# Kernel tuning notes

Measured on AMD Instinct MI355X. Metric: run time of the kernel, lower is better.

The kernel has to match this reference:

```python
import jax, jax.numpy as jnp
from jax import lax
import numpy as np

D_MODEL = 2048
BATCH = 4
SEQ = 4096
DEPTH = 4
DEC_BATCH = 8
DEC_SEQ = 16

CHUNK = 64
MA_HEADS = 8
MA_HEAD_DIM = 256
MA_WIDTH = MA_HEADS * MA_HEAD_DIM
CONV_W = 4
HB_HEADS = 16
HB_KEY_DIM = 128
HB_VAL_DIM = 128
HB_WIDTH = HB_HEADS * HB_KEY_DIM
HB_VWIDTH = HB_HEADS * HB_VAL_DIM
D_FF = 4 * D_MODEL
N_IN = 4 * MA_WIDTH + 2 * HB_WIDTH + 2 * HB_VWIDTH + 2 * D_MODEL + 2 * MA_HEADS
EPS = 1e-6
NEG = -1e30


def rmsnorm(x, g):
    xf = x.astype(jnp.float32)
    y = xf * lax.rsqrt(jnp.mean(xf * xf, axis=-1, keepdims=True) + EPS)
    return (y * g.astype(jnp.float32)).astype(x.dtype)


def head_rmsnorm(h, g):
    y = h * lax.rsqrt(jnp.mean(h * h, axis=-1, keepdims=True) + EPS)
    return y.reshape(h.shape[:2] + (-1,)) * g.astype(jnp.float32)


def to_chunks(a, L):
    B, T = a.shape[:2]
    return jnp.swapaxes(a.reshape((B, T // L, L) + a.shape[2:]), 0, 1)


def from_chunks(a):
    a = jnp.swapaxes(a, 0, 1)
    return a.reshape((a.shape[0], a.shape[1] * a.shape[2]) + a.shape[3:])


def causal_dwconv(buf, u, w, b):
    full = jnp.concatenate([buf.astype(jnp.float32), u], axis=1)
    T = u.shape[1]
    wf = w.astype(jnp.float32)
    y = b.astype(jnp.float32) + full[:, 0:T] * wf[0]
    for j in range(1, CONV_W):
        y = y + full[:, j:j + T] * wf[j]
    return y, full[:, -(CONV_W - 1):]


def mlstm_step(carry, inp):
    c_mat, n_vec, m_run = carry
    q, k, v, ig, lf = inp
    L = q.shape[1]
    mask = jnp.tril(jnp.ones((L, L), dtype=bool))
    b = jnp.swapaxes(jnp.cumsum(lf, axis=1), 1, 2)
    igt = jnp.swapaxes(ig, 1, 2)
    log_d = jnp.where(mask, b[..., :, None] - b[..., None, :] + igt[..., None, :], NEG)
    log_inter = b + m_run[..., None]
    m_t = jnp.maximum(log_inter, jnp.max(log_d, axis=-1))
    d = jnp.exp(log_d - m_t[..., None])
    w_inter = jnp.exp(log_inter - m_t)
    s = jnp.einsum('blhd,bshd->bhls', q, k) * d
    num = (jnp.einsum('bhls,bshv->blhv', s, v)
           + jnp.swapaxes(w_inter, 1, 2)[..., None] * jnp.einsum('blhd,bhdv->blhv', q, c_mat))
    qn = jnp.sum(s, axis=-1) + w_inter * jnp.einsum('blhd,bhd->bhl', q, n_vec)
    denom = jnp.maximum(jnp.abs(qn), jnp.exp(-m_t))
    h = num / jnp.swapaxes(denom, 1, 2)[..., None]
    w_last = jnp.swapaxes(d[..., -1, :], 1, 2)[..., None]
    decay = w_inter[..., -1]
    c_new = decay[..., None, None] * c_mat + jnp.einsum('bshd,bshv->bhdv', k * w_last, v)
    n_new = decay[..., None] * n_vec + jnp.sum(k * w_last, axis=1)
    return (c_new, n_new, m_t[..., -1]), h


def mlstm_scan(q, k, v, ig, lf, c0, n0, m0):
    L = min(CHUNK, q.shape[1])
    xs = (to_chunks(q, L), to_chunks(k, L), to_chunks(v, L), to_chunks(ig, L), to_chunks(lf, L))
    init = (c0.astype(jnp.float32), n0.astype(jnp.float32), m0.astype(jnp.float32))
    (c1, n1, m1), h = lax.scan(mlstm_step, init, xs)
    return from_chunks(h), c1, n1, m1


def hgrn_step(s_mat, inp):
    q, k, v, lf = inp
    L = q.shape[1]
    mask = jnp.tril(jnp.ones((L, L), dtype=bool))[:, :, None, None]
    b = jnp.cumsum(lf, axis=1)
    decay = jnp.exp(jnp.where(mask, b[:, :, None] - b[:, None, :], NEG))
    a = jnp.einsum('btshd,bshd->bhts', decay * q[:, :, None], k)
    o = jnp.einsum('bhts,bshv->bthv', a, v) + jnp.einsum('bthd,bhdv->bthv', q * jnp.exp(b), s_mat)
    b_last = b[:, -1]
    s_new = (jnp.exp(b_last)[..., None] * s_mat
             + jnp.einsum('bshd,bshv->bhdv', k * jnp.exp(b_last[:, None] - b), v))
    return s_new, o


def hgrn_scan(q, k, v, lf, s0):
    L = min(CHUNK, q.shape[1])
    xs = (to_chunks(q, L), to_chunks(k, L), to_chunks(v, L), to_chunks(lf, L))
    s1, o = lax.scan(hgrn_step, s0.astype(jnp.float32), xs)
    return from_chunks(o), s1


def mixer_block(h, conv_buf, c0, n0, m0, s0, lb, w_in, b_in, conv_w, conv_b,
                ma_norm, hb_norm, w_br_a, w_br_b, w_o):
    B, T, _ = h.shape
    dt = h.dtype
    z = (h @ w_in + b_in).astype(jnp.float32)
    cuts = [int(i) for i in np.cumsum([2 * MA_WIDTH, MA_WIDTH, MA_WIDTH, HB_WIDTH, HB_WIDTH,
                                      HB_VWIDTH, HB_VWIDTH, D_MODEL, D_MODEL, MA_HEADS])]
    qk_a, v_a, o_a, q_b, f_b, i_b, og_b, g_a, g_b, ig_a, fg_a = jnp.split(z, cuts, axis=-1)
    qk_a, new_buf = causal_dwconv(conv_buf, qk_a, conv_w, conv_b)
    q_a, k_a = jnp.split(jax.nn.silu(qk_a), 2, axis=-1)
    q_a = q_a.reshape(B, T, MA_HEADS, MA_HEAD_DIM)
    k_a = k_a.reshape(B, T, MA_HEADS, MA_HEAD_DIM) * (MA_HEAD_DIM ** -0.5)
    v_a = v_a.reshape(B, T, MA_HEADS, MA_HEAD_DIM)
    h_a, c1, n1, m1 = mlstm_scan(q_a, k_a, v_a, ig_a, jax.nn.log_sigmoid(fg_a), c0, n0, m0)
    y_a = head_rmsnorm(h_a, ma_norm) * jax.nn.sigmoid(o_a)
    lb = lb.astype(jnp.float32)
    f_gate = lb + (1.0 - lb) * jax.nn.sigmoid(f_b)
    log_f = jnp.log(f_gate)
    k_b = (1.0 - lb) * jax.nn.sigmoid(-f_b)
    q_b = jax.nn.silu(q_b)
    hshape = (B, T, HB_HEADS, HB_KEY_DIM)
    h_b, s1 = hgrn_scan(q_b.reshape(hshape), k_b.reshape(hshape),
                        i_b.reshape(B, T, HB_HEADS, HB_VAL_DIM), log_f.reshape(hshape), s0)
    y_b = head_rmsnorm(h_b, hb_norm) * jax.nn.sigmoid(og_b)
    merged = (jax.nn.sigmoid(g_a) * (y_a.astype(dt) @ w_br_a)
              + jax.nn.sigmoid(g_b) * (y_b.astype(dt) @ w_br_b))
    out = merged.astype(dt) @ w_o
    return out, new_buf, c1, n1, m1, s1


def trunk(x, c, conv_c, st_c, st_n, st_m, st_s, lb_all, ada_w, ada_b, norm1_g, norm2_g,
          w_in, b_in, conv_w, conv_b, ma_norm, hb_norm, w_br_a, w_br_b, w_o, w_up, w_down, final_g):
    cs = jax.nn.silu(c)
    bufs, cms, nvs, mrs, sms = [], [], [], [], []
    for l in range(DEPTH):
        mod = (cs @ ada_w[l] + ada_b[l])[:, None, :]
        sh1, sc1, g1, sh2, sc2, g2 = jnp.split(mod, 6, axis=-1)
        h = rmsnorm(x, norm1_g[l]) * (1 + sc1) + sh1
        out, buf, c1, n1, m1, s1 = mixer_block(h, conv_c[l], st_c[l], st_n[l], st_m[l], st_s[l], lb_all[l],
                                               w_in[l], b_in[l], conv_w[l], conv_b[l], ma_norm[l], hb_norm[l],
                                               w_br_a[l], w_br_b[l], w_o[l])
        x = x + (g1 * out).astype(x.dtype)
        h = rmsnorm(x, norm2_g[l]) * (1 + sc2) + sh2
        u = jnp.square(jax.nn.relu(h @ w_up[l]))
        x = x + (g2 * (u @ w_down[l])).astype(x.dtype)
        bufs.append(buf); cms.append(c1); nvs.append(n1); mrs.append(m1); sms.append(s1)
    y = rmsnorm(x, final_g)
    return y, jnp.stack(bufs), jnp.stack(cms), jnp.stack(nvs), jnp.stack(mrs), jnp.stack(sms)


def setup_inputs(seed: int = 0) -> dict:
    key = jax.random.key(seed)
    ks = jax.random.split(key, 32)
    f32 = jnp.float32

    def nrm(k, shape, s):
        return jax.random.normal(k, shape, f32) * s

    D = D_MODEL
    b_in = nrm(ks[13], (DEPTH, N_IN), 0.02)
    fg_off = jax.random.uniform(ks[14], (DEPTH, MA_HEADS), f32, minval=3.0, maxval=6.0)
    b_in = b_in.at[:, N_IN - MA_HEADS:].add(fg_off)
    return {
        'x_prompt': nrm(ks[0], (BATCH, SEQ, D), 1.0),
        'x_sample': nrm(ks[1], (DEC_BATCH, DEC_SEQ, D), 1.0),
        'cache_conv': nrm(ks[2], (DEPTH, DEC_BATCH, CONV_W - 1, 2 * MA_WIDTH), 1.0),
        'state_mlstm_C': nrm(ks[3], (DEPTH, DEC_BATCH, MA_HEADS, MA_HEAD_DIM, MA_HEAD_DIM), 0.1),
        'state_mlstm_n': nrm(ks[4], (DEPTH, DEC_BATCH, MA_HEADS, MA_HEAD_DIM), 0.1),
        'state_mlstm_m': nrm(ks[5], (DEPTH, DEC_BATCH, MA_HEADS), 1.0),
        'state_hgrn': nrm(ks[6], (DEPTH, DEC_BATCH, HB_HEADS, HB_KEY_DIM, HB_VAL_DIM), 0.3),
        'c_prompt': nrm(ks[7], (BATCH, D), 1.0),
        'c_sample': nrm(ks[8], (DEC_BATCH, D), 1.0),
        'ada_w': nrm(ks[9], (DEPTH, D, 6 * D), 0.5 * D ** -0.5),
        'ada_b': nrm(ks[10], (DEPTH, 6 * D), 0.02),
        'norm1_g': 1.0 + nrm(ks[11], (DEPTH, D), 0.02),
        'norm2_g': 1.0 + nrm(ks[12], (DEPTH, D), 0.02),
        'w_in': nrm(ks[15], (DEPTH, D, N_IN), D ** -0.5),
        'b_in': b_in,
        'conv_w': nrm(ks[16], (DEPTH, CONV_W, 2 * MA_WIDTH), 0.5),
        'conv_b': nrm(ks[17], (DEPTH, 2 * MA_WIDTH), 0.02),
        'ma_norm': 1.0 + nrm(ks[18], (DEPTH, MA_WIDTH), 0.02),
        'hgrn_lb_raw': nrm(ks[19], (DEPTH, HB_WIDTH), 1.0),
        'hb_norm': 1.0 + nrm(ks[20], (DEPTH, HB_VWIDTH), 0.02),
        'w_br_a': nrm(ks[21], (DEPTH, MA_WIDTH, D), MA_WIDTH ** -0.5),
        'w_br_b': nrm(ks[22], (DEPTH, HB_VWIDTH, D), HB_VWIDTH ** -0.5),
        'w_o': nrm(ks[23], (DEPTH, D, D), D ** -0.5),
        'w_up': nrm(ks[24], (DEPTH, D, D_FF), D ** -0.5),
        'w_down': nrm(ks[25], (DEPTH, D_FF, D), D_FF ** -0.5),
        'final_g': 1.0 + nrm(ks[26], (D,), 0.02),
    }


def reference(x_prompt, x_sample, cache_conv, state_mlstm_C, state_mlstm_n, state_mlstm_m, state_hgrn,
              c_prompt, c_sample, ada_w, ada_b, norm1_g, norm2_g, w_in, b_in, conv_w, conv_b, ma_norm,
              hgrn_lb_raw, hb_norm, w_br_a, w_br_b, w_o, w_up, w_down, final_g):
    lb_sm = jax.nn.softmax(hgrn_lb_raw.astype(jnp.float32), axis=0)
    lb_all = jnp.cumsum(lb_sm, axis=0) - lb_sm[0]
    weights = (ada_w, ada_b, norm1_g, norm2_g, w_in, b_in, conv_w, conv_b, ma_norm, hb_norm,
               w_br_a, w_br_b, w_o, w_up, w_down, final_g)
    bp = x_prompt.shape[0]
    f32 = jnp.float32
    z_conv = jnp.zeros((DEPTH, bp, CONV_W - 1, 2 * MA_WIDTH), f32)
    z_c = jnp.zeros((DEPTH, bp, MA_HEADS, MA_HEAD_DIM, MA_HEAD_DIM), f32)
    z_n = jnp.zeros((DEPTH, bp, MA_HEADS, MA_HEAD_DIM), f32)
    z_m = jnp.zeros((DEPTH, bp, MA_HEADS), f32)
    z_s = jnp.zeros((DEPTH, bp, HB_HEADS, HB_KEY_DIM, HB_VAL_DIM), f32)
    y_prompt, conv_p, c_p, n_p, m_p, s_p = trunk(x_prompt, c_prompt, z_conv, z_c, z_n, z_m, z_s,
                                                 lb_all, *weights)
    y_sample, conv_s, c_s, n_s, m_s, s_s = trunk(x_sample, c_sample, cache_conv, state_mlstm_C,
                                                 state_mlstm_n, state_mlstm_m, state_hgrn,
                                                 lb_all, *weights)
    return (y_prompt, y_sample, conv_p, c_p, n_p, m_p, s_p, conv_s, c_s, n_s, m_s, s_s)
```

## Files before the change

kernel.hip:

```cpp
#include <hip/hip_runtime.h>
#include <cstdio>
#include <cstdint>
#ifndef MK_PER_PHASE
#define MK_PER_PHASE 0
#endif
namespace pg8 {
#define PG8_LAS __attribute__((address_space(3)))
typedef unsigned short bf16_t;
typedef short bf16x8 __attribute__((ext_vector_type(8)));
typedef float f32x4 __attribute__((ext_vector_type(4)));
typedef unsigned u32x4 __attribute__((ext_vector_type(4)));
constexpr int BM = 256, BK = 64, HALF = 128, HTB = HALF * BK * 2  , STAGE_BYTES = 8 * HTB, NXCD = 8, WGM = 8;

__host__ __device__ __forceinline__ int lds_byte(int r, int c) { const int st = (r >> 4) * 2 + (c >> 5), rr = r & 15, cc = c & 31, ob = rr * 64 + cc * 2; return st * 1024 + (ob ^ (((ob >> 9) & 1) << 5)); }
__host__ __device__ __forceinline__ void stage_rc(int b, int& R, int& C) { const int st = b / 1024, sb = b % 1024, swz = sb ^ (((sb >> 9) & 1) << 5); R = (st >> 1) * 16 + swz / 64; C = (st & 1) * 32 + (swz % 64) / 2; }
__host__ __device__ __forceinline__ int perm32(int rho) { const int n = rho >> 4, i = rho & 15; return 8 * (i >> 2) + 4 * n + (i & 3); }

struct Unit { int pm, pn, k0, nt, half, narrow; };
struct Gemm { const bf16_t* A; const bf16_t* Bt; int M, N, K; };

struct StaticOrder {
    int nM, nN, nwg, G, c;
    __host__ __device__ void init(int M, int N, int G_, int c_) { nM = M / BM; nN = N / BM; nwg = nM * nN; G = G_; c = c_; }
    __host__ __device__ __forceinline__ bool next(int i, Unit& u) const {
// ... 312 lines not shown
}

constexpr size_t MiB = 1u << 20;
constexpr size_t WS_CTL = 0, CTL_ZERO_BYTES = 1 * MiB;
constexpr size_t WS_MOD = 1 * MiB;
constexpr size_t WS_LB = 4 * MiB;
constexpr size_t WS_BIN = 4 * MiB + 65536;
constexpr size_t WS_E1 = 5 * MiB, WS_E2 = 8 * MiB;
constexpr size_t WS_G = 11 * MiB;
constexpr size_t WS_W = 16 * MiB;
constexpr size_t W_WIN = 0, W_WBA = 81 * MiB, W_WBB = 89 * MiB, W_WO = 97 * MiB, W_WUP = 105 * MiB, W_WDN = 137 * MiB, W_LAYER = 169 * MiB;
constexpr size_t WS_X = 692 * MiB;
constexpr size_t WS_H = 822 * MiB;
constexpr size_t WS_Z = 887 * MiB;
constexpr size_t WS_QA = 1546 * MiB;
constexpr size_t WS_KA = 1611 * MiB;
constexpr size_t WS_QB = 1676 * MiB;
constexpr size_t WS_KB = 1741 * MiB;
constexpr size_t WS_HA = 1806 * MiB;
constexpr size_t WS_HB = 1936 * MiB;
constexpr size_t WS_GP = 2066 * MiB;
constexpr size_t WS_END = 2072 * MiB;
static_assert((size_t)NINP * D * 2 <= 81 * MiB && (size_t)MP * NINP * 2 <= (WS_QA - WS_Z) && (size_t)MP * D * 2 == 65 * MiB && WS_W + 4 * W_LAYER <= WS_X, "ws map");
constexpr int CW_BAR = 4096;

constexpr size_t O_YP = 0, O_YS = O_YP + (size_t)MPR * D, O_CONVP = O_YS + (size_t)MS * D, O_CP = O_CONVP + (size_t)DEPTH * NB * 3 * 4096,
    O_NP = O_CP + (size_t)DEPTH * NB * 8 * 65536, O_MP = O_NP + (size_t)DEPTH * NB * 8 * 256, O_SP = O_MP + (size_t)DEPTH * NB * 8,
    O_CONVS = O_SP + (size_t)DEPTH * NB * 16 * 16384, O_CS = O_CONVS + (size_t)DEPTH * NSB * 3 * 4096, O_NS = O_CS + (size_t)DEPTH * NSB * 8 * 65536,
    O_MS = O_NS + (size_t)DEPTH * NSB * 8 * 256, O_SS = O_MS + (size_t)DEPTH * NSB * 8, O_END = O_SS + (size_t)DEPTH * NSB * 16 * 16384;

constexpr int RING_OFF = 0, RING_BYTES = 131072;
constexpr int LDS_BYTES = 155648;
constexpr int MISC_OFF = LDS_BYTES - 256;
constexpr int SC_Q = 0, SC_K = 33792, SC_VT = 67584, SC_VW = 79104, SC_CT = 90624, SC_P = 132864, SC_H = 142080, SC_END = 151296;
constexpr int LQB = 528;
constexpr int LVB = 144;
constexpr int HS_Q = 0, HS_K = 17408, HS_VT = 34816, HS_ST = 44032, HS_P = 61440, HS_H = 70656;
constexpr int LHB = 272;
static_assert(SC_END <= MISC_OFF, "LDS map");

#define GAS __attribute__((address_space(1)))
#define LAS __attribute__((address_space(3)))
#define DI __device__ __forceinline__
typedef unsigned short bf16;
typedef float f32x4 __attribute__((ext_vector_type(4)));
typedef unsigned u32x2 __attribute__((ext_vector_type(2)));
// ... 94 lines not shown
    else if ((r -= I1) < I1) { W = in[21] + (size_t)l * D * D; WT = (bf16*)(wl + W_WBB); K = D; Nsrc = D; Npad = D; }
    else if ((r -= I1) < I1) { W = in[22] + (size_t)l * D * D; WT = (bf16*)(wl + W_WO); K = D; Nsrc = D; Npad = D; }
    else if ((r -= I1) < I4) { W = in[23] + (size_t)l * D * DFF; WT = (bf16*)(wl + W_WUP); K = D; Nsrc = DFF; Npad = DFF; }
    else { r -= I4; W = in[24] + (size_t)l * DFF * D; WT = (bf16*)(wl + W_WDN); K = DFF; Nsrc = D; Npad = D; }
    const int nblk = Npad / 64; t.W = W; t.WT = WT; t.K = K; t.Nsrc = Nsrc; t.k0 = 64 * (r / nblk); t.n0 = 64 * (r % nblk);
}
DI void p0_item_load(const TItem& t, int lane, f32x4 (&v)[16]) {
    const int nq = lane & 15, kr = lane >> 4, n = t.n0 + 4 * nq; const bool ok = n < t.Nsrc;
#pragma unroll
    for (int i = 0; i < 16; ++i) v[i] = ok ? *(const GAS f32x4*)(t.W + (size_t)(t.k0 + 4 * i + kr) * t.Nsrc + n) : (f32x4){0.f, 0.f, 0.f, 0.f};
}
DI void p0_item_store(const TItem& t, int lane, const f32x4 (&v)[16], LAS float* scr) {
    const int nq = lane & 15, kr = lane >> 4;
#pragma unroll
    for (int i = 0; i < 16; ++i) { LAS float* s = scr + (4 * i + kr) * 65 + 4 * nq; s[0] = v[i].x; s[1] = v[i].y; s[2] = v[i].z; s[3] = v[i].w; }
    LDS_WAIT(); asm volatile("" ::: "memory");
#pragma unroll
    for (int j = 0; j < 8; ++j) { const int pr = lane + 64 * j, nn = pr >> 3, c = pr & 7; const LAS float* s = scr + (8 * c) * 65 + nn;
        u32x4 o; o.x = cvtpk(s[0 * 65], s[1 * 65]); o.y = cvtpk(s[2 * 65], s[3 * 65]); o.z = cvtpk(s[4 * 65], s[5 * 65]); o.w = cvtpk(s[6 * 65], s[7 * 65]);
        *(GAS u32x4*)(t.WT + (size_t)(t.n0 + nn) * t.K + t.k0 + 8 * c) = o; }
    LDS_WAIT(); asm volatile("" ::: "memory");
}

DI void p0_convert_weights(const Ctx& F, int l0, int l1, int w, int nw) {
    LAS float* scr = (LAS float*)(F.lds + F.wave * 16640);
    constexpr int IL = 32 * (NINP / 64) + 3 * 32 * 32 + 32 * 128 + 128 * 32;
    const int first = l0 * IL, NIT = l1 * IL;
    f32x4 va[16], vb[16]; TItem ta, tb;
    int it = first + w;
    if (it < NIT) { p0_item_decode(F, it, ta); p0_item_load(ta, F.lane, va); }
    while (it < NIT) {
        const int itn = it + nw;
        if (itn < NIT) { p0_item_decode(F, itn, tb); p0_item_load(tb, F.lane, vb); }
        p0_item_store(ta, F.lane, va, scr);
        it = itn; if (it >= NIT) break;
        const int itn2 = it + nw;
        if (itn2 < NIT) { p0_item_decode(F, itn2, ta); p0_item_load(ta, F.lane, va); }
        p0_item_store(tb, F.lane, vb, scr);
        it = itn2;
    }
}

DI void p0_prologue(const Ctx& F) {
    const float* const* in = F.in;
    const int gw = F.bid * 8 + F.wave, NGW = F.G * 8;
    const int gt = F.bid * 512 + F.tid, NGT = F.G * 512;
    {
        LAS float* csT = (LAS float*)F.lds;
        LAS float* red = (LAS float*)(F.lds + 98304);
        for (int i = F.tid; i < 12 * D; i += 512) { const int r = i / D, k = i % D; const float c = r < 4 ? in[7][r * D + k] : in[8][(r - 4) * D + k]; csT[k * 12 + r] = c * sigm(c); }
// ... 3 lines not shown
            const int l = u / (MODW / 256), j0 = (u % (MODW / 256)) * 256;
            const float* wp = in[9] + (size_t)l * D * MODW + (size_t)(256 * F.wave) * MODW + j0 + 4 * F.lane;
            f32x4 acc[12];
#pragma unroll
            for (int r = 0; r < 12; ++r) acc[r] = (f32x4){0.f, 0.f, 0.f, 0.f};
#pragma unroll 8
            for (int k = 0; k < 256; ++k) { const f32x4 w = *(const GAS f32x4*)(wp + (size_t)k * MODW); const LAS f32x4* cp = (const LAS f32x4*)(csT + (256 * F.wave + k) * 12);
                const f32x4 c0 = cp[0], c1 = cp[1], c2 = cp[2];
                acc[0] += w * c0[0]; acc[1] += w * c0[1]; acc[2] += w * c0[2]; acc[3] += w * c0[3]; acc[4] += w * c1[0]; acc[5] += w * c1[1]; acc[6] += w * c1[2]; acc[7] += w * c1[3];
                acc[8] += w * c2[0]; acc[9] += w * c2[1]; acc[10] += w * c2[2]; acc[11] += w * c2[3]; }
#pragma unroll
            for (int hf = 0; hf < 2; ++hf) {
#pragma unroll
                for (int r = 0; r < 6; ++r) *(LAS f32x4*)(red + ((F.wave * 6 + r) * 256 + 4 * F.lane)) = acc[6 * hf + r];
                __syncthreads();
                for (int i = F.tid; i < 6 * 256; i += 512) { const int r = i / 256, c = i % 256; float s = 0.f;
#pragma unroll
                    for (int w = 0; w < 8; ++w) s += red[(w * 6 + r) * 256 + c];
                    MOD[((size_t)l * 12 + 6 * hf + r) * MODW + j0 + c] = s + in[10][(size_t)l * MODW + j0 + c]; }
                __syncthreads();
            }
        }
    }
    p0_convert_weights(F, 0, F.G == 256 ? 1 : DEPTH, gw, NGW);
    {
        f32x4* Xs = (f32x4*)(F.ws + WS_X) + (size_t)MPR * D / 4; const f32x4* xs = (const f32x4*)in[1];
        for (size_t i = gt; i < (size_t)MS * D / 4; i += NGT) Xs[i] = xs[i];
        const size_t pad0 = (size_t)M * D * 2 / 16, pad1 = (size_t)MP * D * 2 / 16;
        u32x4* h4 = (u32x4*)(F.ws + WS_H); u32x4* a4 = (u32x4*)(F.ws + WS_QA); u32x4* b4 = (u32x4*)(F.ws + WS_KA);
        for (size_t i = pad0 + gt; i < pad1; i += NGT) { const u32x4 z = {0u, 0u, 0u, 0u}; h4[i] = z; a4[i] = z; b4[i] = z; }
    }
    {
        float* LB = (float*)(F.ws + WS_LB);
        for (int d = gt; d < 2048; d += NGT) { float r[4], mx = -1e30f;
#pragma unroll
            for (int l = 0; l < 4; ++l) { r[l] = in[18][l * 2048 + d]; mx = fmaxf(mx, r[l]); }
            float e[4], s = 0.f;
#pragma unroll
            for (int l = 0; l < 4; ++l) { e[l] = __expf(r[l] - mx); s += e[l]; }
            const float inv = 1.0f / s; float cum = 0.f;
#pragma unroll
            for (int l = 0; l < 4; ++l) { if (l > 0) cum += e[l] * inv; LB[l * 2048 + d] = cum; } }
        float* BIN = (float*)(F.ws + WS_BIN);
        for (int i = gt; i < DEPTH * NINP; i += NGT) { const int l = i / NINP, c = i % NINP; BIN[i] = c < NIN ? in[14][(size_t)l * NIN + c] : 0.f; }
    }
}

// ... 44 lines not shown
    constexpr int NGC = 12, CR = 8, NCONV = M / CR, NHG = NCHUNKS * 8;
    const float* G = (const float*)(F.ws + WS_G); float* GP = (float*)(F.ws + WS_GP);
    const bool split = F.G > 2 * NGC;
    if (F.bid < NGC) {
        const int chain = F.bid * 8 + F.wave, lane = F.lane;
        const bool sample = chain >= 32; const int cc = sample ? chain - 32 : chain, b = cc >> 3, h = cc & 7;
        const int row0 = sample ? MPR + b * SSEQ : b * SEQ, nchunk = sample ? 1 : SEQ / 64, Tv = sample ? SSEQ : 64;
        float m_prev = sample ? F.in[5][((size_t)l * NSB + b) * 8 + h] : 0.f;
        float nig = lane < Tv ? G[(size_t)(row0 + lane) * 16 + h] : -1e30f, nfg = lane < Tv ? G[(size_t)(row0 + lane) * 16 + 8 + h] : 0.f;
        for (int c = 0; c < nchunk; ++c) {
            const int r0 = row0 + 64 * c; const float igv = nig, fgv = nfg;
            if (c + 1 < nchunk) { nig = G[(size_t)(r0 + 64 + lane) * 16 + h]; nfg = G[(size_t)(r0 + 64 + lane) * 16 + 8 + h]; }
            const float lfv = lane < Tv ? logsig(fgv) : 0.f;
            float bc = lfv;
#pragma unroll
            for (int o = 1; o < 64; o <<= 1) { const float y = __shfl_up(bc, o); if (lane >= o) bc += y; }
            float gm = igv - bc;
#pragma unroll
            for (int o = 1; o < 64; o <<= 1) { const float y = __shfl_up(gm, o); if (lane >= o) gm = fmaxf(gm, y); }
            const float mt = bc + fmaxf(gm, m_prev);
            const float winter = __expf(bc + m_prev - mt), enm = __expf(-mt);
            const float m_last = __shfl(mt, 63), b_last = __shfl(bc, 63);
            const float wlast = __expf(b_last - bc + igv - m_last);
            if (lane < Tv) { float* gp = GP + ((size_t)(r0 + lane) * 8 + h) * 8; *(f32x4*)gp = (f32x4){bc - mt, igv - bc, winter, enm}; *(f32x4*)(gp + 4) = (f32x4){wlast, mt, 0.f, 0.f}; }
            m_prev = m_last;
        }
        if (split) return;
    }
    const int nb = split ? F.G - NGC : F.G, me = split ? F.bid - NGC : F.bid;
    {
        const int c0 = 8 * F.tid;
        float w[4][8], cb[8];
#pragma unroll
        for (int j = 0; j < 4; ++j) { const f32x4 a = *(const f32x4*)(F.in[15] + ((size_t)l * 4 + j) * 4096 + c0), b = *(const f32x4*)(F.in[15] + ((size_t)l * 4 + j) * 4096 + c0 + 4);
            w[j][0] = a.x; w[j][1] = a.y; w[j][2] = a.z; w[j][3] = a.w; w[j][4] = b.x; w[j][5] = b.y; w[j][6] = b.z; w[j][7] = b.w; }
        { const f32x4 a = *(const f32x4*)(F.in[16] + (size_t)l * 4096 + c0), b = *(const f32x4*)(F.in[16] + (size_t)l * 4096 + c0 + 4);
            cb[0] = a.x; cb[1] = a.y; cb[2] = a.z; cb[3] = a.w; cb[4] = b.x; cb[5] = b.y; cb[6] = b.z; cb[7] = b.w; }
        u32x4 cur[CR + 3], nxt[CR + 3];
#define CV_LOAD(it_, V_) do { const int r0_ = (it_) * CR; const bool hist_ = (r0_ >= MPR) ? (((r0_ - MPR) & (SSEQ - 1)) != 0) : ((r0_ & (SEQ - 1)) != 0); \
        _Pragma("unroll") for (int j = 0; j < CR + 3; ++j) V_[j] = (j >= 3 || hist_) ? *(const GAS u32x4*)(Z + (size_t)(r0_ - 3 + j) * NINP + c0) : (u32x4){0u, 0u, 0u, 0u}; } while (0)
        int it = me;
        if (it < NCONV) CV_LOAD(it, cur);
        for (; it < NCONV; it += nb) {
            const int itn = it + nb;
            if (itn < NCONV) CV_LOAD(itn, nxt);
            const int r0 = it * CR; const bool sample = r0 >= MPR;
            const int t0 = sample ? ((r0 - MPR) & (SSEQ - 1)) : (r0 & (SEQ - 1)); const int bs = sample ? (r0 - MPR) >> 4 : (r0 >> 12);
// ... 127 lines not shown
#define PROBE_S4 1
#endif
#define PROBE_LOOP(n) int reps_ = (n); asm volatile("" : "+s"(reps_)); _Pragma("nounroll") for (int rp_ = 0; rp_ < reps_; ++rp_)
#define MFMA16(a, b, c) __builtin_amdgcn_mfma_f32_16x16x32_bf16((a), (b), (c), 0, 0, 0)

DI void mlstm_unit(LAS unsigned char* lds, const bf16* QA, const bf16* KA, const bf16* Z, const float* GP, bf16* HA,
                   int row0, int nchunk, int Tv, int h, int vs, const float* C0, const float* n0, const float* m0p, float* Cout, float* nout, float* mout) {
    int tid_ = threadIdx.x; asm volatile("" : "+v"(tid_));
    const int tid = tid_, lane = tid & 63, W = __builtin_amdgcn_readfirstlane(tid >> 6), g = lane >> 4, li = lane & 15;
    LAS unsigned char* Qs = lds + SC_Q; LAS unsigned char* Ks = lds + SC_K; LAS unsigned char* VT = lds + SC_VT; LAS unsigned char* VW = lds + SC_VW;
    LAS unsigned char* CTs = lds + SC_CT; LAS unsigned char* Ps = lds + SC_P; LAS unsigned char* Hs = lds + SC_H;
    f32x4 cacc[2][5];
#pragma unroll
    for (int di = 0; di < 2; ++di)
#pragma unroll
        for (int vi = 0; vi < 5; ++vi)
#pragma unroll
            for (int r = 0; r < 4; ++r) { const int d = 16 * (2 * W + di) + 4 * g + r; float v = 0.f;
                if (C0) { if (vi < 4) v = C0[(size_t)d * 256 + 64 * vs + 16 * vi + li]; else if (li == 0) v = n0[d]; }
                cacc[di][vi][r] = v; }
    float m_prev = m0p ? *m0p : 0.f;
    for (int i = tid; i < 16 * 72; i += 512) { const int rr = 64 + i / 72, cc = i % 72;
        *(LAS unsigned short*)(VT + rr * LVB + cc * 2) = (rr == 64 && cc < 64) ? (unsigned short)0x3F80 : (unsigned short)0; *(LAS unsigned short*)(VW + rr * LVB + cc * 2) = 0; }
    u32x4 pq[4], pk[4]; u32x2 pva, pvb; f32x4 pg0, pg1;
#define ML_PREFETCH(c) do { const int r0_ = row0 + 64 * (c); \
        _Pragma("unroll") for (int i = 0; i < 4; ++i) { const int idx = tid + 512 * i, rr = idx >> 5, sg = idx & 31; \
            if (rr < Tv) { pq[i] = *(const GAS u32x4*)(QA + (size_t)(r0_ + rr) * D + 256 * h + 8 * sg); pk[i] = *(const GAS u32x4*)(KA + (size_t)(r0_ + rr) * D + 256 * h + 8 * sg); } \
            else { pq[i] = (u32x4){0u, 0u, 0u, 0u}; pk[i] = (u32x4){0u, 0u, 0u, 0u}; } } \
        { const int fp = tid & 31, vq = tid >> 5; const bf16* vp_ = Z + (size_t)(r0_ + 2 * fp) * NINP + ZVA + 256 * h + 64 * vs + 4 * vq; \
          pva = 2 * fp < Tv ? *(const GAS u32x2*)vp_ : (u32x2){0u, 0u}; pvb = 2 * fp + 1 < Tv ? *(const GAS u32x2*)(vp_ + NINP) : (u32x2){0u, 0u}; } \
        if (lane < Tv) { const float* gp_ = GP + ((size_t)(r0_ + lane) * 8 + h) * 8; pg0 = *(const GAS f32x4*)gp_; pg1 = *(const GAS f32x4*)(gp_ + 4); } \
        else { pg0 = (f32x4){0.f, -1e30f, 0.f, 1.f}; pg1 = (f32x4){0.f, 0.f, 0.f, 0.f}; } } while (0)
    ML_PREFETCH(0);
    for (int c = 0; c < nchunk; ++c) {
        const int r0 = row0 + 64 * c;
        const float gx = pg0[0], gy = pg0[1], winter = pg0[2], enm = pg0[3], wlast = pg1[0];
        const float m_last = __shfl(pg1[1], Tv - 1), decay = __shfl(winter, Tv - 1);
        { PROBE_LOOP(PROBE_ST) { asm volatile("" ::: "memory");
#pragma unroll
        for (int i = 0; i < 4; ++i) { const int idx = tid + 512 * i, rr = idx >> 5, sg = idx & 31; *(LAS u32x4*)(Qs + rr * LQB + sg * 16) = pq[i]; *(LAS u32x4*)(Ks + rr * LQB + sg * 16) = pk[i]; }
        {
          const int fp = tid & 31, vq = tid >> 5; const float wa = __shfl(wlast, 2 * fp), wb = __shfl(wlast, 2 * fp + 1);
          const unsigned a0 = pva.x, a1 = pva.y, b0 = pvb.x, b1 = pvb.y;
          const unsigned r0w = (a0 & 0xffffu) | (b0 << 16), r1w = (a0 >> 16) | (b0 & 0xffff0000u), r2w = (a1 & 0xffffu) | (b1 << 16), r3w = (a1 >> 16) | (b1 & 0xffff0000u);
          const unsigned s0w = cvtpk(__uint_as_float(a0 << 16) * wa, __uint_as_float(b0 << 16) * wb), s1w = cvtpk(__uint_as_float(a0 & 0xffff0000u) * wa, __uint_as_float(b0 & 0xffff0000u) * wb);
          const unsigned s2w = cvtpk(__uint_as_float(a1 << 16) * wa, __uint_as_float(b1 << 16) * wb), s3w = cvtpk(__uint_as_float(a1 & 0xffff0000u) * wa, __uint_as_float(b1 & 0xffff0000u) * wb);
          LAS unsigned char* vt = VT + (4 * vq) * LVB + 4 * fp; LAS unsigned char* vw = VW + (4 * vq) * LVB + 4 * fp;
          *(LAS unsigned*)(vt) = r0w; *(LAS unsigned*)(vt + LVB) = r1w; *(LAS unsigned*)(vt + 2 * LVB) = r2w; *(LAS unsigned*)(vt + 3 * LVB) = r3w;
          *(LAS unsigned*)(vw) = s0w; *(LAS unsigned*)(vw + LVB) = s1w; *(LAS unsigned*)(vw + 2 * LVB) = s2w; *(LAS unsigned*)(vw + 3 * LVB) = s3w; }
        if (W == 0) *(LAS unsigned short*)(VW + 64 * LVB + lane * 2) = (unsigned short)(cvtpk(wlast, wlast) & 0xffffu);
#pragma unroll
        for (int di = 0; di < 2; ++di)
#pragma unroll
            for (int vi = 0; vi < 5; ++vi) { u32x2 w; w.x = cvtpk(cacc[di][vi][0], cacc[di][vi][1]); w.y = cvtpk(cacc[di][vi][2], cacc[di][vi][3]);
                *(LAS u32x2*)(CTs + (16 * vi + li) * LQB + (16 * (2 * W + di) + 4 * g) * 2) = w; }
        } }
        LBAR();
        if (c + 1 < nchunk) ML_PREFETCH(c + 1);
        { PROBE_LOOP(PROBE_S2)
        { asm volatile("" ::: "memory");
            const int tt = W & 3, sh = W >> 2;
            f32x4 sacc[2] = {{0.f, 0.f, 0.f, 0.f}, {0.f, 0.f, 0.f, 0.f}};
#pragma unroll
            for (int kk = 0; kk < 8; ++kk) { const bf16x8 bq = frag(Qs, 16 * tt + li, LQB, 64 * kk + 16 * g);
#pragma unroll
                for (int i = 0; i < 2; ++i) if (2 * sh + i <= tt) { const bf16x8 ak = frag(Ks, 16 * (2 * sh + i) + li, LQB, 64 * kk + 16 * g); sacc[i] = MFMA16(ak, bq, sacc[i]); } }
            const int t = 16 * tt + li; const float xt = __shfl(gx, t);
#pragma unroll
            for (int i = 0; i < 2; ++i) { float p[4];
#pragma unroll
                for (int r = 0; r < 4; ++r) { const int s = 16 * (2 * sh + i) + 4 * g + r; const float ys = __shfl(gy, s);
                    p[r] = (s <= t) ? sacc[i][r] * __expf(xt + ys) : 0.f; }
                u32x2 w; w.x = cvtpk(p[0], p[1]); w.y = cvtpk(p[2], p[3]); *(LAS u32x2*)(Ps + t * LVB + (16 * (2 * sh + i) + 4 * g) * 2) = w; }
        } }
        LBAR();
        { PROBE_LOOP(PROBE_S3)
        { asm volatile("" ::: "memory");
            const int tt = W & 3, vh = W >> 2; const int vt0 = 2 * vh, vt1 = 2 * vh + 1;
            f32x4 a1[3], a2[3];
// ... 47 lines not shown
        { const int rr = tid >> 3, sg = tid & 7; if (rr < Tv) *(GAS u32x4*)(HA + (size_t)(r0 + rr) * D + 256 * h + 64 * vs + 8 * sg) = *(const LAS u32x4*)(Hs + rr * LVB + sg * 16); }
    }
#undef ML_PREFETCH
#pragma unroll
    for (int di = 0; di < 2; ++di)
#pragma unroll
        for (int r = 0; r < 4; ++r) { const int d = 16 * (2 * W + di) + 4 * g + r;
#pragma unroll
            for (int vi = 0; vi < 4; ++vi) Cout[(size_t)d * 256 + 64 * vs + 16 * vi + li] = cacc[di][vi][r];
            if (vs == 0 && li == 0) nout[d] = cacc[di][4][r]; }
    if (vs == 0 && tid == 0) *mout = m_prev;
}

DI void hgrn_unit(LAS unsigned char* lds, const bf16* QB, const bf16* KB, const bf16* Z, const float* E1, const float* E2, bf16* HB,
                  int row0, int nchunk, int Tv, int h, int vs, int ci0, const float* S0, float* Sout) {
    int tid_ = threadIdx.x; asm volatile("" : "+v"(tid_));
    const int tid = tid_, lane = tid & 63, W = __builtin_amdgcn_readfirstlane(tid >> 6), g = lane >> 4, li = lane & 15;
    LAS unsigned char* Qs = lds + HS_Q; LAS unsigned char* Ks = lds + HS_K; LAS unsigned char* VT = lds + HS_VT; LAS unsigned char* STs = lds + HS_ST; LAS unsigned char* Ps = lds + HS_P; LAS unsigned char* Hs = lds + HS_H;
    f32x4 sacc[4];
#pragma unroll
    for (int vi = 0; vi < 4; ++vi)
#pragma unroll
        for (int r = 0; r < 4; ++r) sacc[vi][r] = S0 ? S0[(size_t)(16 * W + 4 * g + r) * 128 + 64 * vs + 16 * vi + li] : 0.f;
    u32x4 pq[2], pk[2]; u32x2 pva, pvb; f32x4 pe1, pe2;
#define HG_PREFETCH(c) do { const int r0_ = row0 + 64 * (c); \
        _Pragma("unroll") for (int i = 0; i < 2; ++i) { const int idx = tid + 512 * i, rr = idx >> 4, sg = idx & 15; \
            if (rr < Tv) { pq[i] = *(const GAS u32x4*)(QB + (size_t)(r0_ + rr) * D + 128 * h + 8 * sg); pk[i] = *(const GAS u32x4*)(KB + (size_t)(r0_ + rr) * D + 128 * h + 8 * sg); } \
            else { pq[i] = (u32x4){0u, 0u, 0u, 0u}; pk[i] = (u32x4){0u, 0u, 0u, 0u}; } } \
        { const int fp = tid & 31, vq = tid >> 5; const bf16* vp_ = Z + (size_t)(r0_ + 2 * fp) * NINP + ZIB + 128 * h + 64 * vs + 4 * vq; \
          pva = 2 * fp < Tv ? *(const GAS u32x2*)vp_ : (u32x2){0u, 0u}; pvb = 2 * fp + 1 < Tv ? *(const GAS u32x2*)(vp_ + NINP) : (u32x2){0u, 0u}; } \
        pe1 = *(const GAS f32x4*)(E1 + (size_t)(ci0 + (c)) * 2048 + 128 * h + 16 * W + 4 * g); pe2 = *(const GAS f32x4*)(E2 + (size_t)(ci0 + (c)) * 2048 + 128 * h + 16 * W + 4 * g); } while (0)
    HG_PREFETCH(0);
    for (int c = 0; c < nchunk; ++c) {
        const int r0 = row0 + 64 * c;
        const f32x4 e2 = pe2;
        f32x4 smid[4];
#pragma unroll
        for (int vi = 0; vi < 4; ++vi) smid[vi] = sacc[vi] * pe1;
#pragma unroll
        for (int i = 0; i < 2; ++i) { const int idx = tid + 512 * i, rr = idx >> 4, sg = idx & 15; *(LAS u32x4*)(Qs + rr * LHB + sg * 16) = pq[i]; *(LAS u32x4*)(Ks + rr * LHB + sg * 16) = pk[i]; }
        { const int fp = tid & 31, vq = tid >> 5; const unsigned a0 = pva.x, a1 = pva.y, b0 = pvb.x, b1 = pvb.y; LAS unsigned char* vt = VT + (4 * vq) * LVB + 4 * fp;
          *(LAS unsigned*)(vt) = (a0 & 0xffffu) | (b0 << 16); *(LAS unsigned*)(vt + LVB) = (a0 >> 16) | (b0 & 0xffff0000u); *(LAS unsigned*)(vt + 2 * LVB) = (a1 & 0xffffu) | (b1 << 16); *(LAS unsigned*)(vt + 3 * LVB) = (a1 >> 16) | (b1 & 0xffff0000u); }
#pragma unroll
        for (int vi = 0; vi < 4; ++vi) { u32x2 w; w.x = cvtpk(smid[vi][0], smid[vi][1]); w.y = cvtpk(smid[vi][2], smid[vi][3]); *(LAS u32x2*)(STs + (16 * vi + li) * LHB + (16 * W + 4 * g) * 2) = w; }
        LBAR();
        if (c + 1 < nchunk) HG_PREFETCH(c + 1);
        {
            const int tt = W & 3, sh = W >> 2;
            f32x4 a[2] = {{0.f, 0.f, 0.f, 0.f}, {0.f, 0.f, 0.f, 0.f}};
#pragma unroll
            for (int kk = 0; kk < 4; ++kk) { const bf16x8 bq = frag(Qs, 16 * tt + li, LHB, 64 * kk + 16 * g);
#pragma unroll
                for (int i = 0; i < 2; ++i) if (2 * sh + i <= tt) a[i] = MFMA16(frag(Ks, 16 * (2 * sh + i) + li, LHB, 64 * kk + 16 * g), bq, a[i]); }
            const int t = 16 * tt + li;
#pragma unroll
            for (int i = 0; i < 2; ++i) { float p[4];
#pragma unroll
                for (int r = 0; r < 4; ++r) { const int s = 16 * (2 * sh + i) + 4 * g + r; p[r] = (s <= t) ? a[i][r] : 0.f; }
                u32x2 w; w.x = cvtpk(p[0], p[1]); w.y = cvtpk(p[2], p[3]); *(LAS u32x2*)(Ps + t * LVB + (16 * (2 * sh + i) + 4 * g) * 2) = w; }
        }
        LBAR();
        {
            const int tt = W & 3, vh = W >> 2;
            f32x4 o[2] = {{0.f, 0.f, 0.f, 0.f}, {0.f, 0.f, 0.f, 0.f}};
#pragma unroll
            for (int kk = 0; kk < 2; ++kk) { const bf16x8 ap = frag(Ps, 16 * tt + li, LVB, 64 * kk + 16 * g);
#pragma unroll
// ... 28 lines not shown
    const bf16* Z = (const bf16*)(F.ws + WS_Z);
    const bf16* QA = (const bf16*)(F.ws + WS_QA); const bf16* KA = (const bf16*)(F.ws + WS_KA); const bf16* QB = (const bf16*)(F.ws + WS_QB); const bf16* KB = (const bf16*)(F.ws + WS_KB);
    const float* GP = (const float*)(F.ws + WS_GP); const float* E1 = (const float*)(F.ws + WS_E1); const float* E2 = (const float*)(F.ws + WS_E2);
    bf16* HA = (bf16*)(F.ws + WS_HA); bf16* HB = (bf16*)(F.ws + WS_HB);
    for (int u = F.bid; u < 768; u += F.G) {
        int type, idx, sample;
        if (u < 128) { type = 0; idx = u; sample = 0; } else if (u < 256) { type = 1; idx = u - 128; sample = 0; }
        else if (u < 384) { type = 1; idx = u - 256; sample = 1; } else if (u < 512) { type = 0; idx = u - 384; sample = 1; }
        else if (u < 640) { type = 1; idx = u - 512 + 128; sample = 1; } else { type = 0; idx = u - 640 + 128; sample = 1; }
        if (type == 0) {
            const int b = idx >> 5, h = (idx >> 2) & 7, vs = idx & 3;
            const size_t so = sample ? (size_t)l * NSB + b : (size_t)l * NB + b;
            const float* C0 = sample ? F.in[3] + (so * 8 + h) * 65536 : nullptr; const float* n0 = sample ? F.in[4] + (so * 8 + h) * 256 : nullptr; const float* m0 = sample ? F.in[5] + so * 8 + h : nullptr;
            float* Co = F.out + (sample ? O_CS : O_CP) + (so * 8 + h) * 65536; float* no = F.out + (sample ? O_NS : O_NP) + (so * 8 + h) * 256; float* mo = F.out + (sample ? O_MS : O_MP) + so * 8 + h;
            mlstm_unit(F.lds, QA, KA, Z, GP, HA, sample ? MPR + b * SSEQ : b * SEQ, sample ? 1 : SEQ / 64, sample ? SSEQ : 64, h, vs, C0, n0, m0, Co, no, mo);
        } else {
            const int b = idx >> 5, h = (idx >> 1) & 15, vs = idx & 1;
            const size_t so = sample ? (size_t)l * NSB + b : (size_t)l * NB + b;
            const float* S0 = sample ? F.in[6] + (so * 16 + h) * 16384 : nullptr; float* So = F.out + (sample ? O_SS : O_SP) + (so * 16 + h) * 16384;
            hgrn_unit(F.lds, QB, KB, Z, E1, E2, HB, sample ? MPR + b * SSEQ : b * SEQ, sample ? 1 : SEQ / 64, sample ? SSEQ : 64, h, vs, sample ? NB * 64 + b : b * 64, S0, So);
        }
        __syncthreads();
    }
    if (F.G == 256 && l + 1 < DEPTH && F.bid >= 128) p0_convert_weights(F, l + 1, l + 2, (F.bid - 128) * 8 + F.wave, 128 * 8);
}

constexpr int NPH_LAYER = 10, NPHASES = 1 + DEPTH * NPH_LAYER + 1;
struct Args { const float* in[26]; float* out; unsigned char* ws; int ph_lo, ph_hi; };
static_assert(sizeof(Args) == 26 * 8 + 8 + 8 + 8, "Args has no padding");

__global__ void __launch_bounds__(512, 2) trunk_fwd(Args args) {
    extern __shared__ __attribute__((aligned(16))) unsigned char lds_raw[];
    Ctx F;
    F.lds = (LAS unsigned char*)lds_raw; F.ws = args.ws; F.in = args.in; F.out = args.out;
    F.tid = threadIdx.x; F.lane = F.tid & 63; F.wave = __builtin_amdgcn_readfirstlane(F.tid >> 6); F.G = gridDim.x; F.bid = blockIdx.x;
    volatile LAS unsigned* MISC = (volatile LAS unsigned*)(F.lds + MISC_OFF);
    if (F.tid < 64) MISC[F.tid] = 0u;
    __syncthreads();
    gu32* ctl = (gu32*)(F.ws + WS_CTL);
#if MK_PER_PHASE
#define GRID_BAR() do { } while (0)
#else
    XcdBarrier bar = xcd_barrier_post((unsigned*)(ctl + CW_BAR), MISC + 8);
#define GRID_BAR() xcd_barrier(bar)
#endif
#define LAUNDER() do { unsigned char* w_ = args.ws; float* o_ = args.out; int b_ = blockIdx.x, g_ = gridDim.x; asm volatile("" : "+s"(w_), "+s"(o_), "+s"(b_), "+s"(g_)); F.ws = w_; F.out = o_; F.bid = b_; F.G = g_; } while (0)
    const int lo = args.ph_lo, hi = args.ph_hi;
// ... 89 lines not shown
```

Before: 13.76 ms.

## Split weight conversion between prologue and overlap; coalesce V loads via LDS staging

```diff
diff --git a/kernel.hip b/kernel.hip
--- a/kernel.hip
+++ b/kernel.hip
@@ -358,6 +358,10 @@
 constexpr size_t WS_GP = 2066 * MiB;
 constexpr size_t WS_END = 2072 * MiB;
 static_assert((size_t)NINP * D * 2 <= 81 * MiB && (size_t)MP * NINP * 2 <= (WS_QA - WS_Z) && (size_t)MP * D * 2 == 65 * MiB && WS_W + 4 * W_LAYER <= WS_X, "ws map");
+#ifndef CONV_SPLIT_V
+#define CONV_SPLIT_V 21632
+#endif
+constexpr int CONV_SPLIT = CONV_SPLIT_V;
 constexpr int CW_BAR = 4096;
 
 constexpr size_t O_YP = 0, O_YS = O_YP + (size_t)MPR * D, O_CONVP = O_YS + (size_t)MS * D, O_CP = O_CONVP + (size_t)DEPTH * NB * 3 * 4096,
@@ -498,10 +502,8 @@
     LDS_WAIT(); asm volatile("" ::: "memory");
 }
 
-DI void p0_convert_weights(const Ctx& F, int l0, int l1, int w, int nw) {
+DI void p0_convert_weights(const Ctx& F, int first, int NIT, int w, int nw) {
     LAS float* scr = (LAS float*)(F.lds + F.wave * 16640);
-    constexpr int IL = 32 * (NINP / 64) + 3 * 32 * 32 + 32 * 128 + 128 * 32;
-    const int first = l0 * IL, NIT = l1 * IL;
     f32x4 va[16], vb[16]; TItem ta, tb;
     int it = first + w;
     if (it < NIT) { p0_item_decode(F, it, ta); p0_item_load(ta, F.lane, va); }
@@ -551,7 +553,11 @@
             }
         }
     }
-    p0_convert_weights(F, 0, F.G == 256 ? 1 : DEPTH, gw, NGW);
+    { constexpr int IL = 32 * (NINP / 64) + 3 * 32 * 32 + 32 * 128 + 128 * 32;
+      if (F.G != 256) p0_convert_weights(F, 0, DEPTH * IL, gw, NGW);
+      else { p0_convert_weights(F, 0, IL, gw, NGW);
+#pragma unroll 1
+             for (int l = 1; l < DEPTH; ++l) p0_convert_weights(F, l * IL + CONV_SPLIT, (l + 1) * IL, gw, NGW); } }
     {
         f32x4* Xs = (f32x4*)(F.ws + WS_X) + (size_t)MPR * D / 4; const f32x4* xs = (const f32x4*)in[1];
         for (size_t i = gt; i < (size_t)MS * D / 4; i += NGT) Xs[i] = xs[i];
@@ -642,7 +648,7 @@
             const float winter = __expf(bc + m_prev - mt), enm = __expf(-mt);
             const float m_last = __shfl(mt, 63), b_last = __shfl(bc, 63);
             const float wlast = __expf(b_last - bc + igv - m_last);
-            if (lane < Tv) { float* gp = GP + ((size_t)(r0 + lane) * 8 + h) * 8; *(f32x4*)gp = (f32x4){bc - mt, igv - bc, winter, enm}; *(f32x4*)(gp + 4) = (f32x4){wlast, mt, 0.f, 0.f}; }
+            if (lane < Tv) { float* gp = GP + ((size_t)h * MP + (r0 + lane)) * 8;   *(f32x4*)gp = (f32x4){bc - mt, igv - bc, winter, enm}; *(f32x4*)(gp + 4) = (f32x4){wlast, mt, 0.f, 0.f}; }
             m_prev = m_last;
         }
         if (split) return;
@@ -816,14 +822,13 @@
     float m_prev = m0p ? *m0p : 0.f;
     for (int i = tid; i < 16 * 72; i += 512) { const int rr = 64 + i / 72, cc = i % 72;
         *(LAS unsigned short*)(VT + rr * LVB + cc * 2) = (rr == 64 && cc < 64) ? (unsigned short)0x3F80 : (unsigned short)0; *(LAS unsigned short*)(VW + rr * LVB + cc * 2) = 0; }
-    u32x4 pq[4], pk[4]; u32x2 pva, pvb; f32x4 pg0, pg1;
+    u32x4 pq[4], pk[4], pv; f32x4 pg0, pg1;
 #define ML_PREFETCH(c) do { const int r0_ = row0 + 64 * (c); \
         _Pragma("unroll") for (int i = 0; i < 4; ++i) { const int idx = tid + 512 * i, rr = idx >> 5, sg = idx & 31; \
             if (rr < Tv) { pq[i] = *(const GAS u32x4*)(QA + (size_t)(r0_ + rr) * D + 256 * h + 8 * sg); pk[i] = *(const GAS u32x4*)(KA + (size_t)(r0_ + rr) * D + 256 * h + 8 * sg); } \
             else { pq[i] = (u32x4){0u, 0u, 0u, 0u}; pk[i] = (u32x4){0u, 0u, 0u, 0u}; } } \
-        { const int fp = tid & 31, vq = tid >> 5; const bf16* vp_ = Z + (size_t)(r0_ + 2 * fp) * NINP + ZVA + 256 * h + 64 * vs + 4 * vq; \
-          pva = 2 * fp < Tv ? *(const GAS u32x2*)vp_ : (u32x2){0u, 0u}; pvb = 2 * fp + 1 < Tv ? *(const GAS u32x2*)(vp_ + NINP) : (u32x2){0u, 0u}; } \
-        if (lane < Tv) { const float* gp_ = GP + ((size_t)(r0_ + lane) * 8 + h) * 8; pg0 = *(const GAS f32x4*)gp_; pg1 = *(const GAS f32x4*)(gp_ + 4); } \
+        { const int rr = tid >> 3, sg = tid & 7; pv = rr < Tv ? *(const GAS u32x4*)(Z + (size_t)(r0_ + rr) * NINP + ZVA + 256 * h + 64 * vs + 8 * sg) : (u32x4){0u, 0u, 0u, 0u}; } \
+        if (lane < Tv) { const float* gp_ = GP + ((size_t)h * MP + (r0_ + lane)) * 8; pg0 = *(const GAS f32x4*)gp_; pg1 = *(const GAS f32x4*)(gp_ + 4); } \
         else { pg0 = (f32x4){0.f, -1e30f, 0.f, 1.f}; pg1 = (f32x4){0.f, 0.f, 0.f, 0.f}; } } while (0)
     ML_PREFETCH(0);
     for (int c = 0; c < nchunk; ++c) {
@@ -833,8 +838,18 @@
         { PROBE_LOOP(PROBE_ST) { asm volatile("" ::: "memory");
 #pragma unroll
         for (int i = 0; i < 4; ++i) { const int idx = tid + 512 * i, rr = idx >> 5, sg = idx & 31; *(LAS u32x4*)(Qs + rr * LQB + sg * 16) = pq[i]; *(LAS u32x4*)(Ks + rr * LQB + sg * 16) = pk[i]; }
+        { const int rr = tid >> 3, sg = tid & 7; *(LAS u32x4*)(Ps + rr * LVB + sg * 16) = pv; }
+        if (W == 0) *(LAS unsigned short*)(VW + 64 * LVB + lane * 2) = (unsigned short)(cvtpk(wlast, wlast) & 0xffffu);
+#pragma unroll
+        for (int di = 0; di < 2; ++di)
+#pragma unroll
+            for (int vi = 0; vi < 5; ++vi) { u32x2 w; w.x = cvtpk(cacc[di][vi][0], cacc[di][vi][1]); w.y = cvtpk(cacc[di][vi][2], cacc[di][vi][3]);
+                *(LAS u32x2*)(CTs + (16 * vi + li) * LQB + (16 * (2 * W + di) + 4 * g) * 2) = w; }
+        } }
+        LBAR();
         {
           const int fp = tid & 31, vq = tid >> 5; const float wa = __shfl(wlast, 2 * fp), wb = __shfl(wlast, 2 * fp + 1);
+          const u32x2 pva = *(const LAS u32x2*)(Ps + (2 * fp) * LVB + vq * 8), pvb = *(const LAS u32x2*)(Ps + (2 * fp + 1) * LVB + vq * 8);
           const unsigned a0 = pva.x, a1 = pva.y, b0 = pvb.x, b1 = pvb.y;
           const unsigned r0w = (a0 & 0xffffu) | (b0 << 16), r1w = (a0 >> 16) | (b0 & 0xffff0000u), r2w = (a1 & 0xffffu) | (b1 << 16), r3w = (a1 >> 16) | (b1 & 0xffff0000u);
           const unsigned s0w = cvtpk(__uint_as_float(a0 << 16) * wa, __uint_as_float(b0 << 16) * wb), s1w = cvtpk(__uint_as_float(a0 & 0xffff0000u) * wa, __uint_as_float(b0 & 0xffff0000u) * wb);
@@ -842,13 +857,6 @@
           LAS unsigned char* vt = VT + (4 * vq) * LVB + 4 * fp; LAS unsigned char* vw = VW + (4 * vq) * LVB + 4 * fp;
           *(LAS unsigned*)(vt) = r0w; *(LAS unsigned*)(vt + LVB) = r1w; *(LAS unsigned*)(vt + 2 * LVB) = r2w; *(LAS unsigned*)(vt + 3 * LVB) = r3w;
           *(LAS unsigned*)(vw) = s0w; *(LAS unsigned*)(vw + LVB) = s1w; *(LAS unsigned*)(vw + 2 * LVB) = s2w; *(LAS unsigned*)(vw + 3 * LVB) = s3w; }
-        if (W == 0) *(LAS unsigned short*)(VW + 64 * LVB + lane * 2) = (unsigned short)(cvtpk(wlast, wlast) & 0xffffu);
-#pragma unroll
-        for (int di = 0; di < 2; ++di)
-#pragma unroll
-            for (int vi = 0; vi < 5; ++vi) { u32x2 w; w.x = cvtpk(cacc[di][vi][0], cacc[di][vi][1]); w.y = cvtpk(cacc[di][vi][2], cacc[di][vi][3]);
-                *(LAS u32x2*)(CTs + (16 * vi + li) * LQB + (16 * (2 * W + di) + 4 * g) * 2) = w; }
-        } }
         LBAR();
         if (c + 1 < nchunk) ML_PREFETCH(c + 1);
         { PROBE_LOOP(PROBE_S2)
@@ -942,13 +950,12 @@
     for (int vi = 0; vi < 4; ++vi)
 #pragma unroll
         for (int r = 0; r < 4; ++r) sacc[vi][r] = S0 ? S0[(size_t)(16 * W + 4 * g + r) * 128 + 64 * vs + 16 * vi + li] : 0.f;
-    u32x4 pq[2], pk[2]; u32x2 pva, pvb; f32x4 pe1, pe2;
+    u32x4 pq[2], pk[2], pv; f32x4 pe1, pe2;
 #define HG_PREFETCH(c) do { const int r0_ = row0 + 64 * (c); \
         _Pragma("unroll") for (int i = 0; i < 2; ++i) { const int idx = tid + 512 * i, rr = idx >> 4, sg = idx & 15; \
             if (rr < Tv) { pq[i] = *(const GAS u32x4*)(QB + (size_t)(r0_ + rr) * D + 128 * h + 8 * sg); pk[i] = *(const GAS u32x4*)(KB + (size_t)(r0_ + rr) * D + 128 * h + 8 * sg); } \
             else { pq[i] = (u32x4){0u, 0u, 0u, 0u}; pk[i] = (u32x4){0u, 0u, 0u, 0u}; } } \
-        { const int fp = tid & 31, vq = tid >> 5; const bf16* vp_ = Z + (size_t)(r0_ + 2 * fp) * NINP + ZIB + 128 * h + 64 * vs + 4 * vq; \
-          pva = 2 * fp < Tv ? *(const GAS u32x2*)vp_ : (u32x2){0u, 0u}; pvb = 2 * fp + 1 < Tv ? *(const GAS u32x2*)(vp_ + NINP) : (u32x2){0u, 0u}; } \
+        { const int rr = tid >> 3, sg = tid & 7; pv = rr < Tv ? *(const GAS u32x4*)(Z + (size_t)(r0_ + rr) * NINP + ZIB + 128 * h + 64 * vs + 8 * sg) : (u32x4){0u, 0u, 0u, 0u}; } \
         pe1 = *(const GAS f32x4*)(E1 + (size_t)(ci0 + (c)) * 2048 + 128 * h + 16 * W + 4 * g); pe2 = *(const GAS f32x4*)(E2 + (size_t)(ci0 + (c)) * 2048 + 128 * h + 16 * W + 4 * g); } while (0)
     HG_PREFETCH(0);
     for (int c = 0; c < nchunk; ++c) {
@@ -959,10 +966,13 @@
         for (int vi = 0; vi < 4; ++vi) smid[vi] = sacc[vi] * pe1;
 #pragma unroll
         for (int i = 0; i < 2; ++i) { const int idx = tid + 512 * i, rr = idx >> 4, sg = idx & 15; *(LAS u32x4*)(Qs + rr * LHB + sg * 16) = pq[i]; *(LAS u32x4*)(Ks + rr * LHB + sg * 16) = pk[i]; }
-        { const int fp = tid & 31, vq = tid >> 5; const unsigned a0 = pva.x, a1 = pva.y, b0 = pvb.x, b1 = pvb.y; LAS unsigned char* vt = VT + (4 * vq) * LVB + 4 * fp;
+        { const int rr = tid >> 3, sg = tid & 7; *(LAS u32x4*)(Ps + rr * LVB + sg * 16) = pv; }
+#pragma unroll
+        for (int vi = 0; vi < 4; ++vi) { u32x2 w; w.x = cvtpk(smid[vi][0], smid[vi][1]); w.y = cvtpk(smid[vi][2], smid[vi][3]); *(LAS u32x2*)(STs + (16 * vi + li) * LHB + (16 * W + 4 * g) * 2) = w; }
+        LBAR();
+        { const int fp = tid & 31, vq = tid >> 5; const u32x2 pva = *(const LAS u32x2*)(Ps + (2 * fp) * LVB + vq * 8), pvb = *(const LAS u32x2*)(Ps + (2 * fp + 1) * LVB + vq * 8);
+          const unsigned a0 = pva.x, a1 = pva.y, b0 = pvb.x, b1 = pvb.y; LAS unsigned char* vt = VT + (4 * vq) * LVB + 4 * fp;
           *(LAS unsigned*)(vt) = (a0 & 0xffffu) | (b0 << 16); *(LAS unsigned*)(vt + LVB) = (a0 >> 16) | (b0 & 0xffff0000u); *(LAS unsigned*)(vt + 2 * LVB) = (a1 & 0xffffu) | (b1 << 16); *(LAS unsigned*)(vt + 3 * LVB) = (a1 >> 16) | (b1 & 0xffff0000u); }
-#pragma unroll
-        for (int vi = 0; vi < 4; ++vi) { u32x2 w; w.x = cvtpk(smid[vi][0], smid[vi][1]); w.y = cvtpk(smid[vi][2], smid[vi][3]); *(LAS u32x2*)(STs + (16 * vi + li) * LHB + (16 * W + 4 * g) * 2) = w; }
         LBAR();
         if (c + 1 < nchunk) HG_PREFETCH(c + 1);
         {
@@ -1037,7 +1047,7 @@
         }
         __syncthreads();
     }
-    if (F.G == 256 && l + 1 < DEPTH && F.bid >= 128) p0_convert_weights(F, l + 1, l + 2, (F.bid - 128) * 8 + F.wave, 128 * 8);
+    if (F.G == 256 && l + 1 < DEPTH && F.bid >= 128) { constexpr int IL = 32 * (NINP / 64) + 3 * 32 * 32 + 32 * 128 + 128 * 32; p0_convert_weights(F, (l + 1) * IL, (l + 1) * IL + CONV_SPLIT, (F.bid - 128) * 8 + F.wave, 128 * 8); }
 }
 
 constexpr int NPH_LAYER = 10, NPHASES = 1 + DEPTH * NPH_LAYER + 1;
```

Result: no change. 13.66 ms (-0.7%).
